# Kernel optimization log

Hardware: AMD Instinct MI355X
Metric: run time of the kernel (lower is better)

## Reference

```python
import jax, jax.numpy as jnp
from jax import lax

D_MODEL = 1024
BATCH = 8
SEQ = 4096
DEPTH = 2
DEC_BATCH = 32
DEC_SEQ = 32
PAST_LEN = 2048

CHUNK = 64
Q_BLOCK = 128
MIX_WIDTH = D_MODEL
FOX_HEADS = 8
FOX_HEAD_DIM = MIX_WIDTH // 2 // FOX_HEADS
FOX_WIDTH = FOX_HEADS * FOX_HEAD_DIM
MLA_HEADS = 4
MLA_NOPE_DIM = 128
MLA_ROPE_DIM = 64
MLA_V_DIM = MIX_WIDTH // 2 // MLA_HEADS
MLA_WIDTH = MLA_HEADS * MLA_V_DIM
MLA_Q_RANK = 256
MLA_KV_RANK = 128
ROPE_THETA = 10000.0
N_MEM = 256
X_HEADS = 4
X_HEAD_DIM = D_MODEL // X_HEADS
D_FF = 4 * D_MODEL
EPS = 1e-6
FORGET_BIAS = 2.0
IN_SPLITS = [FOX_WIDTH, 2 * FOX_WIDTH, 3 * FOX_WIDTH, 3 * FOX_WIDTH + FOX_HEADS,
             3 * FOX_WIDTH + FOX_HEADS + MLA_Q_RANK,
             3 * FOX_WIDTH + FOX_HEADS + MLA_Q_RANK + MLA_KV_RANK]
IN_COLS = 3 * FOX_WIDTH + FOX_HEADS + MLA_Q_RANK + MLA_KV_RANK + MLA_ROPE_DIM


def rmsnorm(x, g):
    xf = x.astype(jnp.float32)
    y = xf * lax.rsqrt(jnp.mean(jnp.square(xf), axis=-1, keepdims=True) + EPS)
    return (y * g.astype(jnp.float32)).astype(x.dtype)


def rope(x, pos):
    half = x.shape[-1] // 2
    inv = ROPE_THETA ** (-jnp.arange(half, dtype=jnp.float32) / half)
    ang = pos.astype(jnp.float32)[:, None] * inv[None, :]
    shape = (1, x.shape[1]) + (1,) * (x.ndim - 3) + (half,)
    cos = jnp.cos(ang).reshape(shape)
    sin = jnp.sin(ang).reshape(shape)
    xf = x.astype(jnp.float32)
    x1, x2 = xf[..., :half], xf[..., half:]
    return jnp.concatenate([x1 * cos - x2 * sin, x2 * cos + x1 * sin], axis=-1).astype(x.dtype)


def attend(q, k, v, q_pos, k_pos, mask_kind, f_q=None, f_k=None):
    scale = q.shape[-1] ** -0.5
    s = jnp.einsum("bqhd,bkhd->bhqk", q, k).astype(jnp.float32) * scale
    if f_q is not None:
        s = s + (jnp.swapaxes(f_q, 1, 2)[:, :, :, None] - jnp.swapaxes(f_k, 1, 2)[:, :, None, :])
    if mask_kind == "frame":
        allowed = k_pos[None, :] <= q_pos[:, None]
    else:
        allowed = (k_pos[None, :] // CHUNK) <= (q_pos[:, None] // CHUNK)
    s = jnp.where(allowed[None, None], s, -jnp.inf)
    p = jax.nn.softmax(s, axis=-1)
    return jnp.einsum("bhqk,bkhd->bqhd", p.astype(v.dtype), v)


def sweep_attention(q, k, v, q_pos, k_pos, mask_kind, f_q=None, f_k=None):
    b, sq, h, _ = q.shape
    if sq % Q_BLOCK != 0:
        return attend(q, k, v, q_pos, k_pos, mask_kind, f_q, f_k)
    nb = sq // Q_BLOCK

    def to_blocks(a):
        return jnp.moveaxis(a.reshape((b, nb, Q_BLOCK) + a.shape[2:]), 1, 0)

    qb = to_blocks(q)
    pb = q_pos.reshape(nb, Q_BLOCK)
    if f_q is None:
        out = lax.map(lambda a: attend(a[0], k, v, a[1], k_pos, mask_kind), (qb, pb))
    else:
        out = lax.map(lambda a: attend(a[0], k, v, a[1], k_pos, mask_kind, a[2], f_k),
                      (qb, pb, to_blocks(f_q)))
    return jnp.moveaxis(out, 0, 1).reshape(b, sq, h, v.shape[-1])


def memory_kv(mem, g, w_mk, w_mv):
    b, n, _ = mem.shape
    m = rmsnorm(mem, g)
    return ((m @ w_mk).reshape(b, n, X_HEADS, X_HEAD_DIM),
            (m @ w_mv).reshape(b, n, X_HEADS, X_HEAD_DIM))


def cross_attention(h, mk, mv, w_xq, w_xo):
    b, s, _ = h.shape
    q = (h @ w_xq).reshape(b, s, X_HEADS, X_HEAD_DIM)
    sc = jnp.einsum("bqhd,bkhd->bhqk", q, mk).astype(jnp.float32) * (X_HEAD_DIM ** -0.5)
    p = jax.nn.softmax(sc, axis=-1)
    o = jnp.einsum("bhqk,bkhd->bqhd", p.astype(mv.dtype), mv)
    return o.reshape(b, s, X_HEADS * X_HEAD_DIM) @ w_xo


def setup_inputs(seed: int = 0) -> dict:
    key = jax.random.key(seed)
    ks = jax.random.split(key, 28)
    f32 = jnp.float32

    def nrm(i, shape, scale=1.0):
        return jax.random.normal(ks[i], shape, f32) * scale

    def gain(i, shape):
        return 1.0 + 0.1 * nrm(i, shape)

    return {
        "x_prompt": nrm(0, (BATCH, SEQ, D_MODEL)),
        "x_sample": nrm(1, (DEC_BATCH, DEC_SEQ, D_MODEL)),
        "mem_prompt": nrm(2, (BATCH, N_MEM, D_MODEL)),
        "cache_fox_k": nrm(3, (DEPTH, DEC_BATCH, PAST_LEN, FOX_HEADS, FOX_HEAD_DIM)),
        "cache_fox_v": nrm(4, (DEPTH, DEC_BATCH, PAST_LEN, FOX_HEADS, FOX_HEAD_DIM)),
        "cache_fox_logf": jax.nn.log_sigmoid(FORGET_BIAS + nrm(5, (DEPTH, DEC_BATCH, PAST_LEN, FOX_HEADS))),
        "cache_mla_ckv": nrm(6, (DEPTH, DEC_BATCH, PAST_LEN, MLA_KV_RANK)),
        "cache_mla_krope": nrm(7, (DEPTH, DEC_BATCH, PAST_LEN, MLA_ROPE_DIM)),
        "cache_mem_k": nrm(8, (DEPTH, DEC_BATCH, N_MEM, X_HEADS, X_HEAD_DIM)),
        "cache_mem_v": nrm(9, (DEPTH, DEC_BATCH, N_MEM, X_HEADS, X_HEAD_DIM)),
        "norm_mix": gain(10, (DEPTH, D_MODEL)),
        "w_in": nrm(11, (DEPTH, D_MODEL, IN_COLS), D_MODEL ** -0.5),
        "b_forget": FORGET_BIAS + 0.1 * nrm(12, (DEPTH, FOX_HEADS)),
        "mla_q_norm": gain(13, (DEPTH, MLA_Q_RANK)),
        "w_uq": nrm(14, (DEPTH, MLA_Q_RANK, MLA_HEADS * (MLA_NOPE_DIM + MLA_ROPE_DIM)), MLA_Q_RANK ** -0.5),
        "mla_kv_norm": gain(15, (DEPTH, MLA_KV_RANK)),
        "w_ukv": nrm(16, (DEPTH, MLA_KV_RANK, MLA_HEADS * (MLA_NOPE_DIM + MLA_V_DIM)), MLA_KV_RANK ** -0.5),
        "w_out": nrm(17, (DEPTH, MIX_WIDTH, D_MODEL), MIX_WIDTH ** -0.5),
        "norm_cross": gain(18, (DEPTH, D_MODEL)),
        "norm_mem": gain(19, (DEPTH, D_MODEL)),
        "w_xq": nrm(20, (DEPTH, D_MODEL, X_HEADS * X_HEAD_DIM), D_MODEL ** -0.5),
        "w_mk": nrm(21, (DEPTH, D_MODEL, X_HEADS * X_HEAD_DIM), D_MODEL ** -0.5),
        "w_mv": nrm(22, (DEPTH, D_MODEL, X_HEADS * X_HEAD_DIM), D_MODEL ** -0.5),
        "w_xo": nrm(23, (DEPTH, X_HEADS * X_HEAD_DIM, D_MODEL), (X_HEADS * X_HEAD_DIM) ** -0.5),
        "norm_mlp": gain(24, (DEPTH, D_MODEL)),
        "w_up": nrm(25, (DEPTH, D_MODEL, D_FF), D_MODEL ** -0.5),
        "w_down": nrm(26, (DEPTH, D_FF, D_MODEL), D_FF ** -0.5),
        "norm_final": gain(27, (D_MODEL,)),
    }


def reference(x_prompt, x_sample, mem_prompt, cache_fox_k, cache_fox_v, cache_fox_logf,
              cache_mla_ckv, cache_mla_krope, cache_mem_k, cache_mem_v,
              norm_mix, w_in, b_forget, mla_q_norm, w_uq, mla_kv_norm, w_ukv, w_out,
              norm_cross, norm_mem, w_xq, w_mk, w_mv, w_xo, norm_mlp, w_up, w_down, norm_final):

    def mixers(h, pos, l, past):
        b, s, _ = h.shape
        z = h @ w_in[l]
        q_f, k_f, v_f, g_f, c_q, c_kv, k_r = jnp.split(z, IN_SPLITS, axis=-1)
        q_f = q_f.reshape(b, s, FOX_HEADS, FOX_HEAD_DIM)
        k_f = k_f.reshape(b, s, FOX_HEADS, FOX_HEAD_DIM)
        v_f = v_f.reshape(b, s, FOX_HEADS, FOX_HEAD_DIM)
        logf = jax.nn.log_sigmoid((g_f + b_forget[l]).astype(jnp.float32))
        c_kv = rmsnorm(c_kv, mla_kv_norm[l])
        k_r = rope(k_r, pos)
        rows = (k_f, v_f, logf, c_kv, k_r)
        if past is None:
            kf, vf, lf, ckv, kr, k_pos = k_f, v_f, logf, c_kv, k_r, pos
        else:
            pk, pv, plf, pckv, pkr = past
            kf = jnp.concatenate([pk, k_f], axis=1)
            vf = jnp.concatenate([pv, v_f], axis=1)
            lf = jnp.concatenate([plf.astype(jnp.float32), logf], axis=1)
            ckv = jnp.concatenate([pckv, c_kv], axis=1)
            kr = jnp.concatenate([pkr, k_r], axis=1)
            k_pos = jnp.arange(pk.shape[1] + s)
        cum = jnp.cumsum(lf, axis=1)
        fox = sweep_attention(q_f, kf, vf, pos, k_pos, "frame", cum[:, -s:], cum)
        sk = ckv.shape[1]
        q_m = (rmsnorm(c_q, mla_q_norm[l]) @ w_uq[l]).reshape(b, s, MLA_HEADS, MLA_NOPE_DIM + MLA_ROPE_DIM)
        q_m = jnp.concatenate([q_m[..., :MLA_NOPE_DIM], rope(q_m[..., MLA_NOPE_DIM:], pos)], axis=-1)
        kv = (ckv @ w_ukv[l]).reshape(b, sk, MLA_HEADS, MLA_NOPE_DIM + MLA_V_DIM)
        k_m = jnp.concatenate([kv[..., :MLA_NOPE_DIM],
                               jnp.broadcast_to(kr[:, :, None, :], (b, sk, MLA_HEADS, MLA_ROPE_DIM))], axis=-1)
        mla = sweep_attention(q_m, k_m, kv[..., MLA_NOPE_DIM:], pos, k_pos, "chunk")
        mixed = jnp.concatenate([fox.reshape(b, s, FOX_WIDTH), mla.reshape(b, s, MLA_WIDTH)], axis=-1)
        return mixed @ w_out[l], rows

    def layer(x, pos, l, past, mk, mv):
        mix, rows = mixers(rmsnorm(x, norm_mix[l]), pos, l, past)
        x = x + mix
        x = x + cross_attention(rmsnorm(x, norm_cross[l]), mk, mv, w_xq[l], w_xo[l])
        hm = rmsnorm(x, norm_mlp[l])
        x = x + jnp.square(jax.nn.relu(hm @ w_up[l])) @ w_down[l]
        return x, rows

    pos_p = jnp.arange(x_prompt.shape[1])
    pos_s = cache_fox_k.shape[2] + jnp.arange(x_sample.shape[1])
    xp, xs = x_prompt, x_sample
    rows_p, rows_s, mk_p, mv_p = [], [], [], []
    for l in range(DEPTH):
        mk, mv = memory_kv(mem_prompt, norm_mem[l], w_mk[l], w_mv[l])
        xp, rp = layer(xp, pos_p, l, None, mk, mv)
        past = (cache_fox_k[l], cache_fox_v[l], cache_fox_logf[l], cache_mla_ckv[l], cache_mla_krope[l])
        xs, rs = layer(xs, pos_s, l, past, cache_mem_k[l], cache_mem_v[l])
        rows_p.append(rp)
        rows_s.append(rs)
        mk_p.append(mk)
        mv_p.append(mv)

    def stack(rows, i):
        return jnp.stack([r[i] for r in rows])

    y_prompt = rmsnorm(xp, norm_final)
    y_sample = rmsnorm(xs, norm_final)
    return (y_prompt, y_sample,
            stack(rows_p, 0), stack(rows_p, 1), stack(rows_p, 2), stack(rows_p, 3), stack(rows_p, 4),
            jnp.stack(mk_p), jnp.stack(mv_p),
            stack(rows_s, 0), stack(rows_s, 1), stack(rows_s, 2), stack(rows_s, 3), stack(rows_s, 4))
```

## Files before the change

kernel.hip:

```cpp
#include <hip/hip_runtime.h>
#include <hip/hip_cooperative_groups.h>
#include <stdint.h>
#include <string.h>
#include <stdio.h>
namespace cg = cooperative_groups;

#ifndef COOP
#define COOP 1
#endif

#ifndef FOX_PF
#define FOX_PF true
#endif
#ifndef MLA_PF
#define MLA_PF true
#endif
#ifndef LB_MIN
#define LB_MIN 2
#endif
#ifndef BM_BIG
#define BM_BIG 256
#endif
#define DI __device__ __forceinline__
typedef unsigned short u16;
typedef short s16x8 __attribute__((ext_vector_type(8)));
typedef short s16x4 __attribute__((ext_vector_type(4)));
typedef __bf16 bfx8 __attribute__((ext_vector_type(8)));
typedef __bf16 bfx2 __attribute__((ext_vector_type(2)));
typedef float f32x16 __attribute__((ext_vector_type(16)));
typedef float f32x4 __attribute__((ext_vector_type(4)));
typedef float f32x2 __attribute__((ext_vector_type(2)));
typedef unsigned u32x4 __attribute__((ext_vector_type(4)));
typedef unsigned u32x2 __attribute__((ext_vector_type(2)));

constexpr int DM = 1024, NB = 8, SEQ = 4096, NL = 2, DB = 32, DS = 32, PAST = 2048;
constexpr int TP = NB * SEQ;
constexpr int TS = DB * DS;
constexpr int TT = TP + TS;
constexpr int SKS = PAST + DS;
constexpr int KROWS = TP + DB * SKS;
constexpr int INC = 1992, INP = 2048;
constexpr int NMEM = 256, MB = NB + DB;
constexpr int DFF = 4096;

constexpr size_t O_Y = 0;
constexpr size_t O_FKP = (size_t)TT * DM;
constexpr size_t O_FVP = O_FKP + (size_t)NL * TP * 512;
constexpr size_t O_FLP = O_FVP + (size_t)NL * TP * 512;
constexpr size_t O_CKP = O_FLP + (size_t)NL * TP * 8;
constexpr size_t O_KRP = O_CKP + (size_t)NL * TP * 128;
constexpr size_t O_MKP = O_KRP + (size_t)NL * TP * 64;
constexpr size_t O_MVP = O_MKP + (size_t)NL * NB * NMEM * 1024;
constexpr size_t O_FKS = O_MVP + (size_t)NL * NB * NMEM * 1024;
constexpr size_t O_FVS = O_FKS + (size_t)NL * TS * 512;
constexpr size_t O_FLS = O_FVS + (size_t)NL * TS * 512;
constexpr size_t O_CKS = O_FLS + (size_t)NL * TS * 8;
constexpr size_t O_KRS = O_CKS + (size_t)NL * TS * 128;
constexpr size_t O_END = O_KRS + (size_t)NL * TS * 64;

constexpr size_t al256(size_t x) { return (x + 255) / 256 * 256; }
constexpr size_t WE_IN = 0;
constexpr size_t WE_UQ = WE_IN + (size_t)INP * 1024;
constexpr size_t WE_UKV = WE_UQ + (size_t)768 * 256;
constexpr size_t WE_OUT = WE_UKV + (size_t)1024 * 128;
constexpr size_t WE_XQ = WE_OUT + (size_t)1024 * 1024;
constexpr size_t WE_MKV = WE_XQ + (size_t)1024 * 1024;
constexpr size_t WE_XO = WE_MKV + (size_t)2048 * 1024;
constexpr size_t WE_UP = WE_XO + (size_t)1024 * 1024;
constexpr size_t WE_DN = WE_UP + (size_t)4096 * 1024;
constexpr size_t WE_LAYER = WE_DN + (size_t)1024 * 4096;
constexpr size_t WS_WT = 0;
constexpr size_t WS_ROPE = al256(WS_WT + WE_LAYER * 2 * NL);
constexpr size_t WS_ACTA = al256(WS_ROPE + (size_t)4096 * 32 * 8);
constexpr size_t WS_QF = al256(WS_ACTA + (size_t)TT * 1024 * 2);
constexpr size_t WS_FOXK = al256(WS_QF + (size_t)TT * 512 * 2);
constexpr size_t WS_FOXV = al256(WS_FOXK + (size_t)KROWS * 512 * 2);
constexpr size_t WS_CUM = al256(WS_FOXV + (size_t)KROWS * 512 * 2);
constexpr size_t WS_ZC = al256(WS_CUM + (size_t)KROWS * 8 * 4);
constexpr size_t WS_CQN = al256(WS_ZC + (size_t)TT * 448 * 4);
constexpr size_t WS_CKV = al256(WS_CQN + (size_t)TT * 256 * 2);
constexpr size_t WS_KROPE = al256(WS_CKV + (size_t)KROWS * 128 * 2);
constexpr size_t WS_MEMK = al256(WS_KROPE + (size_t)KROWS * 64 * 2);
constexpr size_t WS_MEMV = al256(WS_MEMK + (size_t)NL * MB * NMEM * 1024 * 2);
constexpr size_t WS_HMEM = al256(WS_MEMV + (size_t)NL * MB * NMEM * 1024 * 2);
constexpr size_t WS_R1 = al256(WS_HMEM + (size_t)NL * NB * NMEM * 1024 * 2);
constexpr size_t R1_KV = 0;
constexpr size_t R1_QM = al256((size_t)KROWS * 1024 * 2);
constexpr size_t R1_U = 0;
constexpr size_t R1_XQ = 0;
constexpr size_t WS_BAR = al256(WS_R1 + (size_t)TT * 4096 * 2);
constexpr size_t WS_END = al256(WS_BAR + 3456 * 4);
static_assert(R1_QM + (size_t)TT * 768 * 2 <= (size_t)TT * 4096 * 2, "R1 overflow");

constexpr int SMEM_BYTES = 65536;

struct Params {
  const float* in[28];
  float* out;
  char* ws;
  int wv;
  int pad;
};

DI int get_bid() { int t = blockIdx.x; asm volatile("" : "+s"(t)); return t; }
DI int get_nblk() { int t = gridDim.x; asm volatile("" : "+s"(t)); return t; }
DI int lane_id() { return (int)__builtin_amdgcn_mbcnt_hi(~0u, __builtin_amdgcn_mbcnt_lo(~0u, 0u)); }
DI int get_tid(int wv) { int t = (wv << 6) | lane_id(); asm volatile("" : "+v"(t)); return t; }
DI unsigned pk2(float a, float b) { f32x2 v = {a, b}; return __builtin_bit_cast(unsigned, __builtin_convertvector(v, bfx2)); }
DI u16 f2bf(float a) { return (u16)(pk2(a, 0.f) & 0xffffu); }
DI f32x16 mfma(s16x8 a, s16x8 b, f32x16 c) {
  return __builtin_amdgcn_mfma_f32_32x32x16_bf16(__builtin_bit_cast(bfx8, a), __builtin_bit_cast(bfx8, b), c, 0, 0, 0);
}
DI int crow(int i, int h) { return (i & 3) + 8 * (i >> 2) + 4 * h; }
DI float wave_sum(float v) {
#pragma unroll
  for (int m = 32; m >= 1; m >>= 1) v += __shfl_xor(v, m);
  return v;
}
DI float xhalf_max(float v) {
  auto rr = __builtin_amdgcn_permlane32_swap(__float_as_uint(v), __float_as_uint(v), false, false);
  return fmaxf(__uint_as_float(rr[0]), __uint_as_float(rr[1]));
}
DI float xhalf_sum(float v) {
  auto rr = __builtin_amdgcn_permlane32_swap(__float_as_uint(v), __float_as_uint(v), false, false);
  return __uint_as_float(rr[0]) + __uint_as_float(rr[1]);
}
DI int tok_krow(int tok) {
  if (tok < TP) return tok;
  const int s = tok - TP;
  return TP + (s >> 5) * SKS + PAST + (s & 31);
}
DI int tok_pos(int tok) { return tok < TP ? (tok & (SEQ - 1)) : PAST + ((tok - TP) & 31); }

enum { EPI_IN = 0, EPI_MEM, EPI_UQ, EPI_KV, EPI_RESID, EPI_XQ, EPI_UP, EPI_RESID0 };

template <int EPI, int MI>
DI void epilogue(const Params& P, int l, f32x16 (&acc)[MI][2], int mw, int nw, int r, int h) {
  float* out = P.out;
  char* ws = P.ws;
  if constexpr (EPI == EPI_IN) {
    u16* qf = (u16*)(ws + WS_QF);
    u16* fk = (u16*)(ws + WS_FOXK);
    u16* fv = (u16*)(ws + WS_FOXV);
    float* zc = (float*)(ws + WS_ZC);
    const float* bfg = P.in[12] + l * 8;
#pragma unroll
    for (int mi = 0; mi < MI; mi++) {
#pragma unroll
      for (int i = 0; i < 16; i++) {
        const int row = mw + mi * 32 + crow(i, h);
        const int kr = tok_krow(row);
        const bool isp = row < TP;
        const size_t orow = isp ? ((size_t)l * TP + row) : ((size_t)l * TS + (row - TP));
#pragma unroll
        for (int ni = 0; ni < 2; ni++) {
          const int col = nw + ni * 32 + r;
          const float v = acc[mi][ni][i];
          if (col < 512) {
            qf[(size_t)row * 512 + col] = f2bf(v);
          } else if (col < 1024) {
            const int c = col - 512;
            out[(isp ? O_FKP : O_FKS) + orow * 512 + c] = v;
            fk[(size_t)kr * 512 + c] = f2bf(v);
          } else if (col < 1536) {
            const int c = col - 1024;
            out[(isp ? O_FVP : O_FVS) + orow * 512 + c] = v;
            fv[(size_t)kr * 512 + c] = f2bf(v);
          } else if (col < 1544) {
            const int c = col - 1536;
            const float g = v + bfg[c];
            const float ls = fminf(g, 0.f) - __logf(1.f + __expf(-fabsf(g)));
            out[(isp ? O_FLP : O_FLS) + orow * 8 + c] = ls;
          } else if (col < INC) {
            zc[(size_t)row * 448 + (col - 1544)] = v;
          }
        }
      }
    }
  } else if constexpr (EPI == EPI_MEM) {
    u16* mk = (u16*)(ws + WS_MEMK);
    u16* mv = (u16*)(ws + WS_MEMV);
#pragma unroll
    for (int mi = 0; mi < MI; mi++) {
#pragma unroll
      for (int i = 0; i < 16; i++) {
        const int row = mw + mi * 32 + crow(i, h);
#pragma unroll
        for (int ni = 0; ni < 2; ni++) {
          const int col = nw + ni * 32 + r;
          const float v = acc[mi][ni][i];
          const int c = col & 1023;
          const size_t oidx = ((size_t)l * (NB * NMEM) + row) * 1024 + c;
          const size_t bidx = ((size_t)l * (MB * NMEM) + row) * 1024 + c;
          if (col < 1024) { out[O_MKP + oidx] = v; mk[bidx] = f2bf(v); }
          else { out[O_MVP + oidx] = v; mv[bidx] = f2bf(v); }
        }
      }
    }
  } else if constexpr (EPI == EPI_UQ) {
    u16* qm = (u16*)(ws + WS_R1 + R1_QM);
    const f32x2* rt = (const f32x2*)(ws + WS_ROPE);
    const bool isrope = (nw % 192) == 128;
#pragma unroll
    for (int mi = 0; mi < MI; mi++) {
#pragma unroll
      for (int i = 0; i < 16; i++) {
        const int row = mw + mi * 32 + crow(i, h);
        float x1 = acc[mi][0][i], x2 = acc[mi][1][i];
        if (isrope) {
          const f32x2 cs = rt[tok_pos(row) * 32 + r];
          const float o1 = x1 * cs[0] - x2 * cs[1];
          const float o2 = x2 * cs[0] + x1 * cs[1];
          x1 = o1; x2 = o2;
        }
        qm[(size_t)row * 768 + nw + r] = f2bf(x1);
        qm[(size_t)row * 768 + nw + 32 + r] = f2bf(x2);
      }
    }
  } else if constexpr (EPI == EPI_KV || EPI == EPI_XQ || EPI == EPI_UP) {
    u16* dst; int ld;
    if constexpr (EPI == EPI_KV) { dst = (u16*)(ws + WS_R1 + R1_KV); ld = 1024; }
    else if constexpr (EPI == EPI_XQ) { dst = (u16*)(ws + WS_R1 + R1_XQ); ld = 1024; }
    else { dst = (u16*)(ws + WS_R1 + R1_U); ld = DFF; }
#pragma unroll
    for (int mi = 0; mi < MI; mi++) {
#pragma unroll
      for (int i = 0; i < 16; i++) {
        const int row = mw + mi * 32 + crow(i, h);
#pragma unroll
        for (int ni = 0; ni < 2; ni++) {
          float v = acc[mi][ni][i];
          if constexpr (EPI == EPI_UP) { v = fmaxf(v, 0.f); v = v * v; }
          dst[(size_t)row * ld + nw + ni * 32 + r] = f2bf(v);
        }
      }
    }
  } else if constexpr (EPI == EPI_RESID || EPI == EPI_RESID0) {
#pragma unroll
    for (int mi = 0; mi < MI; mi++) {
#pragma unroll
      for (int i = 0; i < 16; i++) {
        const int row = mw + mi * 32 + crow(i, h);
#pragma unroll
        for (int ni = 0; ni < 2; ni++) {
          unsafeAtomicAdd(out + (size_t)row * DM + nw + ni * 32 + r, EPI == EPI_RESID0 ? acc[mi][ni][i] * 0.f : acc[mi][ni][i]);
        }
      }
    }
  }
}

enum { MASK_NONE = 0, MASK_FRAME = 1, MASK_CHUNK = 2 };
struct AttnJob {
  const u16* Q; int ldq;
  const u16* K1; int ldk1;
  const u16* K2; int ldk2;
  const u16* V; int ldv;
  u16* O; int ldo;
  const float* cq;
  const float* ck;
  int nq, Sk, qpos0;
  float scale_log2;
  int wv;
};

template <int DQK, int D1, int DVT, int MASK, bool BIAS, bool PREFETCH, int LDQ, int LDK1, int LDK2, int LDV, int LDO>
DI void attn_block(const AttnJob& J, char* smem) {
  constexpr int KP = DQK * 2 + 16;
  constexpr int VP = DVT * 2;
  constexpr int CV = DVT / 8;
  constexpr int NKK = DQK / 16, NDV = DVT / 32;
  constexpr float LOG2E = 1.4426950408889634f;
  char* Ks = smem;
  char* Vs = smem + 64 * KP;
  float* cks = (float*)(smem + 64 * KP + 64 * VP);
  const int tid = get_tid(J.wv), wave = tid >> 6, lane = tid & 63, r = lane & 31, h = lane >> 5;
  const int wq0 = wave * 32;
  const bool active = wq0 < J.nq;
  const int qi = wq0 + r;
  const int qpos = J.qpos0 + qi;
  const int wqmax = J.qpos0 + wq0 + 31;
  const int qmax = J.qpos0 + J.nq - 1;
  const int ntk = (J.Sk + 63) >> 6;
  int nt = ntk;
  if (MASK != MASK_NONE) { const int t2 = (qmax >> 6) + 1; nt = t2 < ntk ? t2 : ntk; }

  s16x8 qf[NKK];
  {
    const u16* qp = J.Q + (size_t)qi * LDQ + h * 8;
#pragma unroll
    for (int kk = 0; kk < NKK; kk++) {
      if (active) qf[kk] = *(const s16x8*)(qp + kk * 16);
      else { s16x8 z = {0, 0, 0, 0, 0, 0, 0, 0}; qf[kk] = z; }
    }
  }
  float cqv = 0.f;
  if (BIAS) { if (active) cqv = J.cq[(size_t)qi * 8] * LOG2E; }

  f32x16 o[NDV];
#pragma unroll
  for (int d = 0; d < NDV; d++)
#pragma unroll
    for (int i = 0; i < 16; i++) o[d][i] = 0.f;
  float m_run = -1e30f, l_run = 0.f;

  constexpr int CK1 = D1 / 8, CK2 = (DQK - D1) / 8;
  constexpr int RP1 = 256 / CK1, NP1 = 64 / RP1;
  constexpr int RP2 = CK2 ? 256 / (CK2 ? CK2 : 1) : 64, NP2 = CK2 ? 64 / RP2 : 0;
  constexpr int RPV = 256 / CV, NPV = 64 / RPV;
  u32x4 rk1[NP1], rk2[NP2 ? NP2 : 1], rv[NPV];
  float rck = 0.f;
  const int tq = (lane & 15) >> 2, tp = lane & 3, tblk = (lane >> 4) & 1;
  const int vswz = (DVT >= 128) ? tq : (tq >> 1);
  const int r1 = tid / CK1, c1 = tid % CK1;
  const int r2 = CK2 ? tid / (CK2 ? CK2 : 1) : 0, c2 = CK2 ? tid % (CK2 ? CK2 : 1) : 0;
  const int r3 = tid / CV, c3 = tid % CV;
  const unsigned k1o = (unsigned)(r1 * LDK1 + c1 * 8) * 2u;
  const unsigned k2o = (unsigned)(r2 * LDK2 + c2 * 8) * 2u;
  const unsigned vo = (unsigned)(r3 * LDV + c3 * 8) * 2u;
  const int k1so = r1 * KP + c1 * 16;
  const int k2so = r2 * KP + D1 * 2 + c2 * 16;
  const int vsw = (DVT >= 128) ? (r3 & 3) : ((r3 >> 1) & 1);
  const int vso = 64 * KP + r3 * VP + (((c3 >> 2) ^ vsw) * 64) + (c3 & 3) * 16;
  const int vro = 64 * KP + (4 * h + tq) * VP + (16 * tblk + 4 * tp) * 2;
  const int kro = r * KP + h * 16;

  auto load_tile = [&](int j) {
    const int kb = j * 64;
#pragma unroll
    for (int i = 0; i < NP1; i++) {
      u32x4 v = {0u, 0u, 0u, 0u};
      if (kb + r1 + i * RP1 < J.Sk) v = *(const u32x4*)((const char*)(J.K1 + (size_t)(kb + i * RP1) * LDK1) + k1o);
      rk1[i] = v;
    }
#pragma unroll
    for (int i = 0; i < NP2; i++) {
      u32x4 v = {0u, 0u, 0u, 0u};
      if (kb + r2 + i * RP2 < J.Sk) v = *(const u32x4*)((const char*)(J.K2 + (size_t)(kb + i * RP2) * LDK2) + k2o);
      rk2[i] = v;
    }
#pragma unroll
    for (int i = 0; i < NPV; i++) {
      u32x4 v = {0u, 0u, 0u, 0u};
      if (kb + r3 + i * RPV < J.Sk) v = *(const u32x4*)((const char*)(J.V + (size_t)(kb + i * RPV) * LDV) + vo);
      rv[i] = v;
    }
    if (BIAS) {
      if (tid < 64) { const int key = kb + tid; rck = key < J.Sk ? J.ck[(size_t)key * 8] * LOG2E : 0.f; }
    }
  };
  auto store_tile = [&]() {
    int a1 = k1so, a2 = k2so, a3 = vso;
    asm volatile("" : "+v"(a1), "+v"(a2), "+v"(a3));
#pragma unroll
    for (int i = 0; i < NP1; i++) *(u32x4*)(smem + a1 + i * RP1 * KP) = rk1[i];
#pragma unroll
    for (int i = 0; i < NP2; i++) *(u32x4*)(smem + a2 + i * RP2 * KP) = rk2[i];
#pragma unroll
    for (int i = 0; i < NPV; i++) *(u32x4*)(smem + a3 + i * RPV * VP) = rv[i];
    if (BIAS) { if (tid < 64) cks[tid] = rck; }
  };

  if (PREFETCH) load_tile(0);
  for (int j = 0; j < nt; j++) {
    __syncthreads();
    if (!PREFETCH) load_tile(j);
    store_tile();
    __syncthreads();
    if (PREFETCH) { if (j + 1 < nt) load_tile(j + 1); }
    const bool need = active && (MASK == MASK_NONE || j * 64 <= wqmax);
    if (need) {
      int kro_l = kro, vro_l = vro;
      asm volatile("" : "+v"(kro_l), "+v"(vro_l));
      const char* krd = smem + kro_l;
      const bool needmask = (MASK == MASK_FRAME && j * 64 + 63 > J.qpos0 + wq0) || (j * 64 + 63 >= J.Sk);
      const int dq = (MASK == MASK_FRAME ? min(qpos, J.Sk - 1) : J.Sk - 1) - j * 64 - 4 * h;
#pragma unroll
      for (int hb = 0; hb < 2; hb++) {
        if (MASK == MASK_FRAME && j * 64 + hb * 32 > wqmax) continue;
        f32x16 p;
#pragma unroll
        for (int i = 0; i < 16; i++) p[i] = 0.f;
#pragma unroll
        for (int kk = 0; kk < NKK; kk++) {
          const s16x8 kf = *(const s16x8*)(krd + hb * 32 * KP + kk * 32);
          p = mfma(kf, qf[kk], p);
        }
        if (BIAS) {
#pragma unroll
          for (int g = 0; g < 4; g++) {
            const f32x4 c0 = *(const f32x4*)(cks + hb * 32 + 8 * g + 4 * h);
#pragma unroll
            for (int e = 0; e < 4; e++) p[4 * g + e] = fmaf(p[4 * g + e], J.scale_log2, cqv - c0[e]);
          }
        } else {
#pragma unroll
          for (int i = 0; i < 16; i++) p[i] *= J.scale_log2;
        }
        if (needmask) {
#pragma unroll
          for (int i = 0; i < 16; i++) {
            const int cc = (i & 3) + 8 * (i >> 2) + 32 * hb;
            p[i] = (cc <= dq) ? p[i] : -1e30f;
          }
        }
        float mx = p[0];
#pragma unroll
        for (int i = 1; i < 16; i++) mx = fmaxf(mx, p[i]);
        mx = xhalf_max(mx);
        const float m_new = fmaxf(m_run, mx);
        const float alpha = __builtin_amdgcn_exp2f(m_run - m_new);
        m_run = m_new;
        float ps = 0.f;
#pragma unroll
        for (int i = 0; i < 16; i++) { p[i] = __builtin_amdgcn_exp2f(p[i] - m_new); ps += p[i]; }
        l_run = l_run * alpha + ps;
        if (__any(alpha != 1.f)) {
#pragma unroll
          for (int d = 0; d < NDV; d++)
#pragma unroll
            for (int i = 0; i < 16; i++) o[d][i] *= alpha;
        }
        s16x8 pb[2];
        {
          u32x4 w;
          w[0] = pk2(p[0], p[1]); w[1] = pk2(p[2], p[3]); w[2] = pk2(p[4], p[5]); w[3] = pk2(p[6], p[7]);
          pb[0] = __builtin_bit_cast(s16x8, w);
          w[0] = pk2(p[8], p[9]); w[1] = pk2(p[10], p[11]); w[2] = pk2(p[12], p[13]); w[3] = pk2(p[14], p[15]);
          pb[1] = __builtin_bit_cast(s16x8, w);
        }
#pragma unroll
        for (int d = 0; d < NDV; d++) {
          const char* vb = smem + (vro_l + ((d ^ vswz) * 64)) + hb * 32 * VP;
#pragma unroll
          for (int s = 0; s < 2; s++) {
            const s16x4 lo = __builtin_amdgcn_ds_read_tr16_b64_v4i16(
                (__attribute__((address_space(3))) s16x4*)(uintptr_t)(vb + (16 * s) * VP));
            const s16x4 hi = __builtin_amdgcn_ds_read_tr16_b64_v4i16(
                (__attribute__((address_space(3))) s16x4*)(uintptr_t)(vb + (16 * s + 8) * VP));
            const s16x8 vf = __builtin_shufflevector(lo, hi, 0, 1, 2, 3, 4, 5, 6, 7);
            o[d] = mfma(vf, pb[s], o[d]);
          }
        }
      }
    }
  }
  const float lt = xhalf_sum(l_run);
  if (active && qi < J.nq) {
    const float inv = 1.f / lt;
    u16* op = J.O + (size_t)qi * LDO + 4 * h;
#pragma unroll
    for (int d = 0; d < NDV; d++) {
#pragma unroll
      for (int g = 0; g < 4; g++) {
        u32x2 w;
        w[0] = pk2(o[d][4 * g] * inv, o[d][4 * g + 1] * inv);
        w[1] = pk2(o[d][4 * g + 2] * inv, o[d][4 * g + 3] * inv);
        *(u32x2*)(op + d * 32 + 8 * g) = w;
      }
    }
  }
}

template <int NR, bool F32OUT>
DI void rms_rows(const float* __restrict__ xbase, size_t rstride, int nvalid, const float* __restrict__ g, void* dbase, size_t dstride, int lane) {
  f32x4 v[NR][4];
#pragma unroll
  for (int j = 0; j < NR; j++)
#pragma unroll
    for (int i = 0; i < 4; i++) {
      if (j < nvalid) v[j][i] = *(const f32x4*)(xbase + (size_t)j * rstride + i * 256 + lane * 4);
      else { f32x4 z = {0.f, 0.f, 0.f, 0.f}; v[j][i] = z; }
    }
  f32x4 gg[4];
#pragma unroll
  for (int i = 0; i < 4; i++) gg[i] = *(const f32x4*)(g + i * 256 + lane * 4);
#pragma unroll
  for (int j = 0; j < NR; j++) {
    float ss = 0.f;
#pragma unroll
    for (int i = 0; i < 4; i++) ss += v[j][i][0] * v[j][i][0] + v[j][i][1] * v[j][i][1] + v[j][i][2] * v[j][i][2] + v[j][i][3] * v[j][i][3];
    ss = wave_sum(ss);
    const float rs = rsqrtf(ss * (1.f / 1024.f) + 1e-6f);
    if (j < nvalid) {
#pragma unroll
      for (int i = 0; i < 4; i++) {
        if (F32OUT) {
          f32x4 w;
          w[0] = v[j][i][0] * rs * gg[i][0]; w[1] = v[j][i][1] * rs * gg[i][1]; w[2] = v[j][i][2] * rs * gg[i][2]; w[3] = v[j][i][3] * rs * gg[i][3];
          *(f32x4*)((float*)dbase + (size_t)j * dstride + i * 256 + lane * 4) = w;
        } else {
          u32x2 w;
          w[0] = pk2(v[j][i][0] * rs * gg[i][0], v[j][i][1] * rs * gg[i][1]);
          w[1] = pk2(v[j][i][2] * rs * gg[i][2], v[j][i][3] * rs * gg[i][3]);
          *(u32x2*)((u16*)dbase + (size_t)j * dstride + i * 256 + lane * 4) = w;
        }
      }
    }
  }
}

DI void cvt_job(const float* __restrict__ src, u16* __restrict__ dst, int nseg, size_t seglen, size_t sstride, size_t dstride, int wv) {
  const size_t upseg = seglen / 8;
  const size_t total = upseg * nseg;
  const size_t stride = (size_t)get_nblk() * 256;
  for (size_t u0 = (size_t)get_bid() * 256 + get_tid(wv); u0 < total; u0 += 4 * stride) {
    f32x4 a[4], b[4];
    size_t so[4], dd[4];
#pragma unroll
    for (int q = 0; q < 4; q++) {
      const size_t u = u0 + q * stride;
      const size_t uu = u < total ? u : u0;
      const size_t sg = uu / upseg, off = (uu - sg * upseg) * 8;
      so[q] = sg * sstride + off; dd[q] = sg * dstride + off;
      a[q] = *(const f32x4*)(src + so[q]);
      b[q] = *(const f32x4*)(src + so[q] + 4);
    }
#pragma unroll
    for (int q = 0; q < 4; q++) {
      if (u0 + q * stride < total) {
        u32x4 w;
        w[0] = pk2(a[q][0], a[q][1]); w[1] = pk2(a[q][2], a[q][3]); w[2] = pk2(b[q][0], b[q][1]); w[3] = pk2(b[q][2], b[q][3]);
        *(u32x4*)(dst + dd[q]) = w;
      }
    }
  }
}

DI void transpose_job(const float* __restrict__ src, u16* __restrict__ dst, int K, int N, int Npad, int& rot, char* smem, int wv) {
  float* tile = (float*)smem;
  const int tk = K / 64, tn = Npad / 64, ntiles = tk * tn;
  const int G = get_nblk();
// ... 211 lines not shown
    for (int j = 0; j < 16; j++) {
      const int p = p0 + j;
      if (j < ppt && p < npos) {
        float* d = cum + (krow0 + p) * 8;
        *(f32x4*)d = va[j] + pa; *(f32x4*)(d + 4) = vb[j] + pb;
      }
    }
  }
}

template <int EPI, int BM>
DI void gemm_phase(const Params& P, int l, const u16* __restrict__ A, int lda, const u16* __restrict__ Bt, int ldb, int K, int M, int N,
                   char* smem, int& rot) {
  constexpr int MI = BM / 64;
  constexpr int STAGE = (BM + 128) * 64;
  constexpr int NSLOT = 65536 / STAGE;
  constexpr int DEPTH = NSLOT - 1;
  constexpr int GPS = MI + 2;
  constexpr int SM = (BM == 256) ? 4 : 8, SNN = 64 / SM;
  const int tid = get_tid(P.wv), wave = tid >> 6, lane = tid & 63, r = lane & 31, h = lane >> 5;
  const int wm = wave >> 1, wn = wave & 1;
  const int TM = M / BM, TN = N >> 7;
  const int G = get_nblk();
  const int bid = get_bid();
  const bool sup = (G == 512) && ((TN % SNN) == 0) && ((TM % SM) == 0);
  const int SN = TN / SNN;
  const int nunits = sup ? (TM / SM) * SN : TM * TN;
  const int ustep = sup ? 8 : G;
  const int slot8 = bid >> 3;
  int u = sup ? (int)((bid + 8 - (rot & 7)) & 7) : (int)((bid + G - (rot % G)) % G);
  rot += nunits;
  if (u >= nunits) return;
  const int lrow = tid >> 2, lc = tid & 3;
  const int pc = (lc ^ ((tid >> 4) & 3)) * 8;
  const int nk = K >> 5;
  const int sw = (r >> 2) & 3;
  const int xo0 = ((0 + h) ^ sw) * 16, xo1 = ((2 + h) ^ sw) * 16;
  const int aro = (wm * (BM / 2) + r) * 64, bro = BM * 64 + (wn * 64 + r) * 64;
  auto tile_of = [&](int uu, int& m0, int& n0) {
    if (sup) { const int sm = uu / SN, sn = uu - sm * SN; m0 = (sm * SM + (slot8 / SNN)) * BM; n0 = (sn * SNN + (slot8 % SNN)) << 7; }
    else { const int mt = uu / TN; m0 = mt * BM; n0 = (uu - mt * TN) << 7; }
  };
  auto issue = [&](int m0, int n0, int ks, int slot) {
    const u16* ag = A + (size_t)(m0 + lrow) * lda + pc + ks * 32;
    const u16* bg = Bt + (size_t)(n0 + lrow) * ldb + pc + ks * 32;
    char* dst = smem + slot * STAGE + tid * 16;
#pragma unroll
    for (int i = 0; i < MI; i++)
      __builtin_amdgcn_global_load_lds((const unsigned*)(ag + (size_t)i * 64 * lda), (__attribute__((address_space(3))) unsigned*)(dst + i * 4096), 16, 0, 0);
#pragma unroll
    for (int i = 0; i < 2; i++)
      __builtin_amdgcn_global_load_lds((const unsigned*)(bg + (size_t)i * 64 * ldb), (__attribute__((address_space(3))) unsigned*)(dst + BM * 64 + i * 4096), 16, 0, 0);
  };
  int m0, n0;
  tile_of(u, m0, n0);
  int ui = u, ki = 0, mi0 = m0, ni0 = n0;
  bool idone = false;
  int pend = 0;
  unsigned g = 0;
  asm volatile("s_waitcnt vmcnt(0) lgkmcnt(0)" ::: "memory");
  __builtin_amdgcn_s_barrier();
#pragma unroll 1
  for (int s = 0; s < DEPTH; s++) {
    if (!idone) {
      issue(mi0, ni0, ki, (g + pend) % NSLOT);
      pend++;
      if (++ki == nk) { ki = 0; ui += ustep; if (ui < nunits) tile_of(ui, mi0, ni0); else idone = true; }
    }
  }
  while (true) {
    f32x16 acc[MI][2];
#pragma unroll
    for (int a = 0; a < MI; a++)
#pragma unroll
      for (int b = 0; b < 2; b++)
#pragma unroll
        for (int i = 0; i < 16; i++) acc[a][b][i] = 0.f;
#pragma unroll 1
    for (int kt = 0; kt < nk; kt++) {
      if (DEPTH == 3) {
        if (pend >= 3) asm volatile("s_waitcnt vmcnt(8)" ::: "memory");
        else if (pend == 2) asm volatile("s_waitcnt vmcnt(4)" ::: "memory");
        else asm volatile("s_waitcnt vmcnt(0)" ::: "memory");
      } else {
        asm volatile("s_waitcnt vmcnt(0)" ::: "memory");
      }
      asm volatile("s_waitcnt lgkmcnt(0)" ::: "memory");
      __builtin_amdgcn_s_barrier();
      if (DEPTH == 1) pend = 0;
      if (!idone) {
        issue(mi0, ni0, ki, (g + (DEPTH == 1 ? 1 : pend)) % NSLOT);
        if (DEPTH == 1) pend = 1;
        if (++ki == nk) { ki = 0; ui += ustep; if (ui < nunits) tile_of(ui, mi0, ni0); else idone = true; }
      } else {
        if (DEPTH != 1) pend--;
      }
      const char* sb = smem + (g % NSLOT) * STAGE;
      g++;
      {
        s16x8 a[MI], a2[MI];
#pragma unroll
        for (int i = 0; i < MI; i++) { a[i] = *(const s16x8*)(sb + aro + i * 32 * 64 + xo0); a2[i] = *(const s16x8*)(sb + aro + i * 32 * 64 + xo1); }
        const s16x8 b0 = *(const s16x8*)(sb + bro + xo0);
        const s16x8 b1 = *(const s16x8*)(sb + bro + 32 * 64 + xo0);
        const s16x8 b2 = *(const s16x8*)(sb + bro + xo1);
        const s16x8 b3 = *(const s16x8*)(sb + bro + 32 * 64 + xo1);
#pragma unroll
        for (int i = 0; i < MI; i++) { acc[i][0] = mfma(a[i], b0, acc[i][0]); acc[i][1] = mfma(a[i], b1, acc[i][1]); }
#pragma unroll
        for (int i = 0; i < MI; i++) { acc[i][0] = mfma(a2[i], b2, acc[i][0]); acc[i][1] = mfma(a2[i], b3, acc[i][1]); }
      }
    }
    epilogue<EPI, MI>(P, l, acc, m0 + wm * (BM / 2), n0 + wn * 64, r, h);
    u += ustep;
    if (u >= nunits) break;
    tile_of(u, m0, n0);
  }
  asm volatile("s_waitcnt vmcnt(0) lgkmcnt(0)" ::: "memory");
}

DI void phase_attn(const Params& P, int l, char* smem) {
  const u16* qf = (const u16*)(P.ws + WS_QF);
  const u16* fk = (const u16*)(P.ws + WS_FOXK);
  const u16* fv = (const u16*)(P.ws + WS_FOXV);
  const float* cum = (const float*)(P.ws + WS_CUM);
  const u16* qm = (const u16*)(P.ws + WS_R1 + R1_QM);
  const u16* kv = (const u16*)(P.ws + WS_R1 + R1_KV);
  const u16* krp = (const u16*)(P.ws + WS_KROPE);
  u16* mixed = (u16*)(P.ws + WS_ACTA);
  constexpr float LOG2E = 1.4426950408889634f;
  const int total = 384 + 32 * 96;
  for (int t = get_bid(); t < total; t += get_nblk()) {
    bool isfox, issample; int b, hd, qb = 0;
    if (t < 256) { isfox = true; issample = true; b = t >> 3; hd = t & 7; }
    else if (t < 384) { isfox = false; issample = true; const int u = t - 256; b = u >> 2; hd = u & 3; }
    else {
      const int u = t - 384; const int grp = u / 96; int w = u % 96; qb = 31 - grp; issample = false;
      if (w < 32) { isfox = false; b = w >> 2; hd = w & 3; }
      else { w -= 32; isfox = true; b = w >> 3; hd = w & 7; }
    }
    AttnJob J;
    J.wv = P.wv;
    size_t tok0, krow0;
    if (issample) { tok0 = (size_t)TP + (size_t)b * DS; krow0 = (size_t)TP + (size_t)b * SKS; J.nq = DS; J.Sk = SKS; J.qpos0 = PAST; }
    else { tok0 = (size_t)b * SEQ + (size_t)qb * 128; krow0 = (size_t)b * SEQ; J.nq = 128; J.Sk = SEQ; J.qpos0 = qb * 128; }
    if (isfox) {
      J.Q = qf + tok0 * 512 + hd * 64; J.ldq = 512;
      J.K1 = fk + krow0 * 512 + hd * 64; J.ldk1 = 512; J.K2 = J.K1; J.ldk2 = 512;
      J.V = fv + krow0 * 512 + hd * 64; J.ldv = 512;
      J.O = mixed + tok0 * 1024 + hd * 64; J.ldo = 1024;
      J.cq = cum + (krow0 + (size_t)J.qpos0) * 8 + hd;
      J.ck = cum + krow0 * 8 + hd;
      J.scale_log2 = 0.125f * LOG2E;
      attn_block<64, 64, 64, MASK_FRAME, true, FOX_PF, 512, 512, 512, 512, 1024>(J, smem);
    } else {
      J.Q = qm + tok0 * 768 + hd * 192; J.ldq = 768;
      J.K1 = kv + krow0 * 1024 + hd * 256; J.ldk1 = 1024;
      J.K2 = krp + krow0 * 64; J.ldk2 = 64;
      J.V = kv + krow0 * 1024 + hd * 256 + 128; J.ldv = 1024;
      J.O = mixed + tok0 * 1024 + 512 + hd * 128; J.ldo = 1024;
      J.cq = nullptr; J.ck = nullptr;
      J.scale_log2 = 0.07216878364870322f * LOG2E;
      attn_block<192, 128, 128, MASK_CHUNK, false, MLA_PF, 768, 1024, 64, 1024, 1024>(J, smem);
    }
  }
}

DI void phase_cross(const Params& P, int l, char* smem) {
  const u16* xq = (const u16*)(P.ws + WS_R1 + R1_XQ);
  const u16* mk = (const u16*)(P.ws + WS_MEMK) + (size_t)l * MB * NMEM * 1024;
  const u16* mv = (const u16*)(P.ws + WS_MEMV) + (size_t)l * MB * NMEM * 1024;
  u16* xo = (u16*)(P.ws + WS_ACTA);
  constexpr float LOG2E = 1.4426950408889634f;
  const int nsamp = DB * 4 * 2;
  const int total = nsamp + 256 * 4 * 2;
  for (int t = get_bid(); t < total; t += get_nblk()) {
    AttnJob J;
    J.wv = P.wv;
    size_t tok0; int mb, hd, half;
    if (t < nsamp) { const int b = t >> 3; hd = (t >> 1) & 3; half = t & 1; tok0 = (size_t)TP + (size_t)b * DS; mb = NB + b; J.nq = DS; }
    else { const int u = t - nsamp; const int qbk = u >> 3; hd = (u >> 1) & 3; half = u & 1; tok0 = (size_t)qbk * 128; mb = qbk >> 5; J.nq = 128; }
    J.Sk = NMEM; J.qpos0 = 0;
    J.Q = xq + tok0 * 1024 + hd * 256; J.ldq = 1024;
    J.K1 = mk + (size_t)mb * NMEM * 1024 + hd * 256; J.ldk1 = 1024; J.K2 = J.K1; J.ldk2 = 1024;
    J.V = mv + (size_t)mb * NMEM * 1024 + hd * 256 + half * 128; J.ldv = 1024;
    J.O = xo + tok0 * 1024 + hd * 256 + half * 128; J.ldo = 1024;
    J.cq = nullptr; J.ck = nullptr;
    J.scale_log2 = 0.0625f * LOG2E;
    attn_block<256, 256, 128, MASK_NONE, false, false, 1024, 1024, 1024, 1024, 1024>(J, smem);
  }
}

#define XB_TMO      128
#define XB_XCNT(j)  (256  + 64 * (j))
#define XB_XSUB(j)  (1280 + 64 * (j))
#define XB_XGEN(j)  (2304 + 64 * (j))
#define XB_TOP      3328
#define XB_TOPGEN   3392
#define XCD_BAR_WORDS 3456
#define XB_SPIN_CAP (1u << 20)
DI unsigned xb_ld(unsigned* p) { return __hip_atomic_load(p, __ATOMIC_RELAXED, __HIP_MEMORY_SCOPE_AGENT); }
DI unsigned xb_add(unsigned* p, unsigned v) { return __hip_atomic_fetch_add(p, v, __ATOMIC_RELAXED, __HIP_MEMORY_SCOPE_AGENT); }
DI unsigned xb_xcc_id() { return (unsigned)__builtin_amdgcn_s_getreg((3 << 11) | 20) & 0xFu; }
#define XB_SPIN(cond, bar) do { unsigned _sp = 0; while (cond) { __builtin_amdgcn_s_sleep(1); \
    if ((++_sp & 255u) == 0u) { if (xb_ld(&(bar)[XB_TMO])) break; if (_sp > XB_SPIN_CAP) { atomicAdd(&(bar)[XB_TMO], 1u); break; } } } } while (0)
DI void xb_census(unsigned* bar, unsigned x, unsigned& nloc, unsigned& nx) {
  const unsigned G = gridDim.x;
  unsigned sum, cnt, mine, sp = 0u;
  for (;;) {
    sum = 0u; cnt = 0u; mine = 0u;
#pragma unroll
    for (unsigned j = 0; j < 16; ++j) { const unsigned c = xb_ld(&bar[XB_XCNT(j)]); sum += c; cnt += (c > 0u) ? 1u : 0u; mine = (j == x) ? c : mine; }
    if (sum == G) break;
    __builtin_amdgcn_s_sleep(1);
    if ((++sp & 255u) == 0u) { if (xb_ld(&bar[XB_TMO])) break; if (sp > XB_SPIN_CAP) { atomicAdd(&bar[XB_TMO], 1u); break; } }
  }
  nloc = mine > 0u ? mine : 1u; nx = cnt > 0u ? cnt : 1u;
}
DI void xcd_barrier(unsigned* bar, unsigned x, unsigned nloc, unsigned nx, int wv) {
  asm volatile("s_waitcnt vmcnt(0)" ::: "memory");
  __syncthreads();
  if (wv == 0 && lane_id() == 0) {
    __builtin_amdgcn_s_waitcnt(0);
    const unsigned old = xb_add(&bar[XB_XSUB(x)], 1u);
    const unsigned gen = old / nloc;
    if (old + 1u == (gen + 1u) * nloc) {
      __builtin_amdgcn_fence(__ATOMIC_RELEASE, "agent");
      asm volatile("s_waitcnt vmcnt(0)" ::: "memory");
      const unsigned og = xb_add(&bar[XB_TOP], 1u);
      const unsigned tg = og / nx;
      if (og + 1u == (tg + 1u) * nx) xb_add(&bar[XB_TOPGEN], 1u);
      else XB_SPIN(xb_ld(&bar[XB_TOPGEN]) == tg, bar);
      __builtin_amdgcn_fence(__ATOMIC_ACQUIRE, "agent");
      xb_add(&bar[XB_XGEN(x)], 1u);
      asm volatile("s_waitcnt vmcnt(0)" ::: "memory");
    } else {
      XB_SPIN(xb_ld(&bar[XB_XGEN(x)]) == gen, bar);
      __builtin_amdgcn_fence(__ATOMIC_ACQUIRE, "agent");
      asm volatile("s_waitcnt vmcnt(0)" ::: "memory");
    }
  }
  __syncthreads();
}

constexpr int NPHASE = 2 + 13 * NL;

DI void run_phase(const Params& P, int ph, char* smem, bool dup = false) {
  if (ph == 0) { phase_prep(P, smem); return; }
  if (ph == NPHASE - 1) { phase_final(P); return; }
  const int l = (ph - 1) / 13, k = (ph - 1) % 13;
  char* ws = P.ws;
  const u16* actA = (const u16*)(ws + WS_ACTA);
  int rot = 0;
  switch (k) {
    case 0: phase_norm(P, P.in[10] + l * 1024, l); break;
    case 1:
      gemm_phase<EPI_IN, BM_BIG>(P, l, actA, 1024, wt_ptr(P, l, WE_IN), 1024, 1024, TT, INP, smem, rot);
      if (l == 0) {
        for (int l2 = 0; l2 < NL; l2++)
          gemm_phase<EPI_MEM, 128>(P, l2, (const u16*)(ws + WS_HMEM) + (size_t)l2 * NB * NMEM * 1024, 1024, wt_ptr(P, l2, WE_MKV), 1024, 1024,
                              NB * NMEM, 2048, smem, rot);
      }
      break;
    case 2: phase_post(P, l, smem); break;
    case 3:
      gemm_phase<EPI_KV, 128>(P, l, (const u16*)(ws + WS_CKV), 128, wt_ptr(P, l, WE_UKV), 128, 128, KROWS, 1024, smem, rot);
      gemm_phase<EPI_UQ, 128>(P, l, (const u16*)(ws + WS_CQN), 256, wt_ptr(P, l, WE_UQ), 256, 256, TT, 768, smem, rot);
      break;
    case 4: phase_attn(P, l, smem); break;
    case 5: if (dup) gemm_phase<EPI_RESID0, 128>(P, l, actA, 1024, wt_ptr(P, l, WE_OUT), 1024, 1024, TT, 1024, smem, rot); else gemm_phase<EPI_RESID, 128>(P, l, actA, 1024, wt_ptr(P, l, WE_OUT), 1024, 1024, TT, 1024, smem, rot); break;
    case 6: phase_norm(P, P.in[18] + l * 1024, -1); break;
    case 7: gemm_phase<EPI_XQ, 128>(P, l, actA, 1024, wt_ptr(P, l, WE_XQ), 1024, 1024, TT, 1024, smem, rot); break;
    case 8: phase_cross(P, l, smem); break;
    case 9: if (dup) gemm_phase<EPI_RESID0, 128>(P, l, actA, 1024, wt_ptr(P, l, WE_XO), 1024, 1024, TT, 1024, smem, rot); else gemm_phase<EPI_RESID, 128>(P, l, actA, 1024, wt_ptr(P, l, WE_XO), 1024, 1024, TT, 1024, smem, rot); break;
    case 10: phase_norm(P, P.in[24] + l * 1024, -1); break;
    case 11: gemm_phase<EPI_UP, BM_BIG>(P, l, actA, 1024, wt_ptr(P, l, WE_UP), 1024, 1024, TT, DFF, smem, rot); break;
    case 12: if (dup) gemm_phase<EPI_RESID0, 128>(P, l, (const u16*)(ws + WS_R1 + R1_U), DFF, wt_ptr(P, l, WE_DN), DFF, DFF, TT, 1024, smem, rot); else gemm_phase<EPI_RESID, 128>(P, l, (const u16*)(ws + WS_R1 + R1_U), DFF, wt_ptr(P, l, WE_DN), DFF, DFF, TT, 1024, smem, rot); break;
  }
}

__global__ void __launch_bounds__(256, LB_MIN) mega(Params P, int ph_lo, int ph_hi) {
  __shared__ __attribute__((aligned(16))) char smem[SMEM_BYTES];
  cg::grid_group grid = cg::this_grid();
  if (ph_hi > 4096) grid.sync();
  unsigned* bar = (unsigned*)(P.ws + WS_BAR);
  const unsigned xb_x = xb_xcc_id();
  unsigned xb_nloc = 1u, xb_nx = 1u;
  if (threadIdx.x == 0) { (void)xb_add(&bar[XB_XCNT(xb_x)], 1u); xb_census(bar, xb_x, xb_nloc, xb_nx); }
  xb_nloc = __builtin_amdgcn_readfirstlane(xb_nloc);
  xb_nx = __builtin_amdgcn_readfirstlane(xb_nx);
  unsigned xb_pack = xb_nloc | (xb_nx << 16) | (xb_x << 24) | ((unsigned)__builtin_amdgcn_readfirstlane(threadIdx.x >> 6) << 28);
  asm volatile("" : "+s"(xb_pack));
  for (int ph = ph_lo; ph < ph_hi; ph++) {
    Params Q = P;
    unsigned pk = xb_pack;
    asm volatile("" : "+s"(Q.out), "+s"(Q.ws), "+s"(pk));
    Q.wv = (int)(pk >> 28);
    run_phase(Q, ph, smem);
    if (ph + 1 < ph_hi) {
      unsigned pk2 = xb_pack;
      asm volatile("" : "+s"(pk2));
      xcd_barrier((unsigned*)(Q.ws + WS_BAR), (pk2 >> 24) & 0xfu, pk2 & 0xffffu, (pk2 >> 16) & 0xffu, (int)(pk2 >> 28));
    }
  }
}

extern "C" void kernel_launch(void* const* d_in, const int* in_sizes, int n_in, void* d_out, int out_size, void* d_ws,
                              size_t ws_size, hipStream_t stream) {
  static int grid_blocks = 0;
  if (!grid_blocks) {
    int dev = 0, cus = 0, per_cu = 0;
    hipGetDevice(&dev);
    hipDeviceGetAttribute(&cus, hipDeviceAttributeMultiprocessorCount, dev);
    hipOccupancyMaxActiveBlocksPerMultiprocessor(&per_cu, mega, 256, 0);
    if (per_cu < 1) per_cu = 1;
    if (per_cu > 2) per_cu = 2;
    grid_blocks = cus * per_cu;
  }
  if (n_in != 28 || (size_t)out_size != O_END || ws_size < WS_END) {
    fprintf(stderr, "kernel_launch: shape/ws mismatch n_in %d out %d (want %zu) ws %zu (want %zu)\n", n_in, out_size, (size_t)O_END, ws_size, (size_t)WS_END);
    return;
  }
  Params p;
  memset(&p, 0, sizeof(p));
  for (int i = 0; i < 28; i++) p.in[i] = (const float*)d_in[i];
  p.out = (float*)d_out;
  p.ws = (char*)d_ws;
  hipMemsetAsync((char*)d_ws + WS_BAR, 0, XCD_BAR_WORDS * 4, stream);
  int lo = 0, hi = NPHASE;
  void* args[] = {&p, &lo, &hi};
  hipError_t e = hipLaunchCooperativeKernel((void*)mega, dim3(grid_blocks), dim3(256), args, 0, stream);
  if (e != hipSuccess) fprintf(stderr, "cooperative launch failed: %s (grid %d)\n", hipGetErrorString(e), grid_blocks);
}
```

Measured before the change: 6.225 ms.

## Use 128-key tiles for forgetting attention and pack bf16 epilogue stores via DPP

Makes the attention key-tile size a template parameter and sets it to 128 for the forgetting-attention heads, halving the number of tile iterations and the barriers between them. MLA and cross-attention keep 64-key tiles. Separately, the KV/XQ/UP GEMM epilogue swaps values between neighbouring lanes with DPP so each lane writes a packed pair of bf16 values as one 32-bit store instead of two 16-bit stores. Larger tiles raise LDS use and register pressure for the prefetch buffers, which may lower occupancy. Any inner code that still assumes 64-key tiles (mask offsets, V read indexing) would be a correctness risk.

New measurement: 6.210 ms. About the same (-0.2%).

```diff
diff --git a/kernel.hip b/kernel.hip
--- a/kernel.hip
+++ b/kernel.hip
@@ -9,6 +9,9 @@
 #define COOP 1
 #endif
 
+#ifndef FOX_KT
+#define FOX_KT 128
+#endif
 #ifndef FOX_PF
 #define FOX_PF true
 #endif
@@ -222,16 +225,21 @@
     if constexpr (EPI == EPI_KV) { dst = (u16*)(ws + WS_R1 + R1_KV); ld = 1024; }
     else if constexpr (EPI == EPI_XQ) { dst = (u16*)(ws + WS_R1 + R1_XQ); ld = 1024; }
     else { dst = (u16*)(ws + WS_R1 + R1_U); ld = DFF; }
+    const bool odd = r & 1;
+    const int colb = nw + (r & ~1);
 #pragma unroll
     for (int mi = 0; mi < MI; mi++) {
 #pragma unroll
-      for (int i = 0; i < 16; i++) {
-        const int row = mw + mi * 32 + crow(i, h);
+      for (int i = 0; i < 16; i += 2) {
+        const int row = mw + mi * 32 + crow(i, h) + (odd ? 1 : 0);
 #pragma unroll
         for (int ni = 0; ni < 2; ni++) {
-          float v = acc[mi][ni][i];
-          if constexpr (EPI == EPI_UP) { v = fmaxf(v, 0.f); v = v * v; }
-          dst[(size_t)row * ld + nw + ni * 32 + r] = f2bf(v);
+          float v0 = acc[mi][ni][i], v1 = acc[mi][ni][i + 1];
+          if constexpr (EPI == EPI_UP) { v0 = fmaxf(v0, 0.f); v0 = v0 * v0; v1 = fmaxf(v1, 0.f); v1 = v1 * v1; }
+          const float send = odd ? v0 : v1;
+          const float recv = __int_as_float(__builtin_amdgcn_mov_dpp(__float_as_int(send), 0xB1, 0xF, 0xF, true));
+          const unsigned w = odd ? pk2(recv, v1) : pk2(v0, recv);
+          *(unsigned*)(dst + (size_t)row * ld + colb + ni * 32) = w;
         }
       }
     }
@@ -264,7 +272,7 @@
   int wv;
 };
 
-template <int DQK, int D1, int DVT, int MASK, bool BIAS, bool PREFETCH, int LDQ, int LDK1, int LDK2, int LDV, int LDO>
+template <int DQK, int D1, int DVT, int MASK, bool BIAS, bool PREFETCH, int LDQ, int LDK1, int LDK2, int LDV, int LDO, int KT>
 DI void attn_block(const AttnJob& J, char* smem) {
   constexpr int KP = DQK * 2 + 16;
   constexpr int VP = DVT * 2;
@@ -272,8 +280,8 @@
   constexpr int NKK = DQK / 16, NDV = DVT / 32;
   constexpr float LOG2E = 1.4426950408889634f;
   char* Ks = smem;
-  char* Vs = smem + 64 * KP;
-  float* cks = (float*)(smem + 64 * KP + 64 * VP);
+  char* Vs = smem + KT * KP;
+  float* cks = (float*)(smem + KT * KP + KT * VP);
   const int tid = get_tid(J.wv), wave = tid >> 6, lane = tid & 63, r = lane & 31, h = lane >> 5;
   const int wq0 = wave * 32;
   const bool active = wq0 < J.nq;
@@ -281,9 +289,9 @@
   const int qpos = J.qpos0 + qi;
   const int wqmax = J.qpos0 + wq0 + 31;
   const int qmax = J.qpos0 + J.nq - 1;
-  const int ntk = (J.Sk + 63) >> 6;
+  const int ntk = (J.Sk + KT - 1) / KT;
   int nt = ntk;
-  if (MASK != MASK_NONE) { const int t2 = (qmax >> 6) + 1; nt = t2 < ntk ? t2 : ntk; }
+  if (MASK != MASK_NONE) { const int t2 = qmax / KT + 1; nt = t2 < ntk ? t2 : ntk; }
 
   s16x8 qf[NKK];
   {
@@ -305,9 +313,9 @@
   float m_run = -1e30f, l_run = 0.f;
 
   constexpr int CK1 = D1 / 8, CK2 = (DQK - D1) / 8;
-  constexpr int RP1 = 256 / CK1, NP1 = 64 / RP1;
-  constexpr int RP2 = CK2 ? 256 / (CK2 ? CK2 : 1) : 64, NP2 = CK2 ? 64 / RP2 : 0;
-  constexpr int RPV = 256 / CV, NPV = 64 / RPV;
+  constexpr int RP1 = 256 / CK1, NP1 = KT / RP1;
+  constexpr int RP2 = CK2 ? 256 / (CK2 ? CK2 : 1) : 64, NP2 = CK2 ? KT / RP2 : 0;
+  constexpr int RPV = 256 / CV, NPV = KT / RPV;
   u32x4 rk1[NP1], rk2[NP2 ? NP2 : 1], rv[NPV];
   float rck = 0.f;
   const int tq = (lane & 15) >> 2, tp = lane & 3, tblk = (lane >> 4) & 1;
@@ -321,12 +329,12 @@
   const int k1so = r1 * KP + c1 * 16;
   const int k2so = r2 * KP + D1 * 2 + c2 * 16;
   const int vsw = (DVT >= 128) ? (r3 & 3) : ((r3 >> 1) & 1);
-  const int vso = 64 * KP + r3 * VP + (((c3 >> 2) ^ vsw) * 64) + (c3 & 3) * 16;
-  const int vro = 64 * KP + (4 * h + tq) * VP + (16 * tblk + 4 * tp) * 2;
+  const int vso = KT * KP + r3 * VP + (((c3 >> 2) ^ vsw) * 64) + (c3 & 3) * 16;
+  const int vro = KT * KP + (4 * h + tq) * VP + (16 * tblk + 4 * tp) * 2;
   const int kro = r * KP + h * 16;
 
   auto load_tile = [&](int j) {
-    const int kb = j * 64;
+    const int kb = j * KT;
 #pragma unroll
     for (int i = 0; i < NP1; i++) {
       u32x4 v = {0u, 0u, 0u, 0u};
@@ -346,7 +354,7 @@
       rv[i] = v;
     }
     if (BIAS) {
-      if (tid < 64) { const int key = kb + tid; rck = key < J.Sk ? J.ck[(size_t)key * 8] * LOG2E : 0.f; }
+      if (tid < KT) { const int key = kb + tid; rck = key < J.Sk ? J.ck[(size_t)key * 8] * LOG2E : 0.f; }
     }
   };
   auto store_tile = [&]() {
@@ -358,7 +366,7 @@
     for (int i = 0; i < NP2; i++) *(u32x4*)(smem + a2 + i * RP2 * KP) = rk2[i];
 #pragma unroll
     for (int i = 0; i < NPV; i++) *(u32x4*)(smem + a3 + i * RPV * VP) = rv[i];
-    if (BIAS) { if (tid < 64) cks[tid] = rck; }
+    if (BIAS) { if (tid < KT) cks[tid] = rck; }
   };
 
   if (PREFETCH) load_tile(0);
@@ -368,16 +376,16 @@
     store_tile();
     __syncthreads();
     if (PREFETCH) { if (j + 1 < nt) load_tile(j + 1); }
-    const bool need = active && (MASK == MASK_NONE || j * 64 <= wqmax);
+    const bool need = active && (MASK == MASK_NONE || j * KT <= wqmax);
     if (need) {
       int kro_l = kro, vro_l = vro;
       asm volatile("" : "+v"(kro_l), "+v"(vro_l));
       const char* krd = smem + kro_l;
-      const bool needmask = (MASK == MASK_FRAME && j * 64 + 63 > J.qpos0 + wq0) || (j * 64 + 63 >= J.Sk);
-      const int dq = (MASK == MASK_FRAME ? min(qpos, J.Sk - 1) : J.Sk - 1) - j * 64 - 4 * h;
-#pragma unroll
-      for (int hb = 0; hb < 2; hb++) {
-        if (MASK == MASK_FRAME && j * 64 + hb * 32 > wqmax) continue;
+      const bool needmask = (MASK == MASK_FRAME && j * KT + KT - 1 > J.qpos0 + wq0) || (j * KT + KT - 1 >= J.Sk);
+      const int dq = (MASK == MASK_FRAME ? min(qpos, J.Sk - 1) : J.Sk - 1) - j * KT - 4 * h;
+#pragma unroll
+      for (int hb = 0; hb < KT / 32; hb++) {
+        if (MASK == MASK_FRAME && j * KT + hb * 32 > wqmax) continue;
         f32x16 p;
 #pragma unroll
         for (int i = 0; i < 16; i++) p[i] = 0.f;
@@ -895,7 +903,7 @@
       J.cq = cum + (krow0 + (size_t)J.qpos0) * 8 + hd;
       J.ck = cum + krow0 * 8 + hd;
       J.scale_log2 = 0.125f * LOG2E;
-      attn_block<64, 64, 64, MASK_FRAME, true, FOX_PF, 512, 512, 512, 512, 1024>(J, smem);
+      attn_block<64, 64, 64, MASK_FRAME, true, FOX_PF, 512, 512, 512, 512, 1024, FOX_KT>(J, smem);
     } else {
       J.Q = qm + tok0 * 768 + hd * 192; J.ldq = 768;
       J.K1 = kv + krow0 * 1024 + hd * 256; J.ldk1 = 1024;
@@ -904,7 +912,7 @@
       J.O = mixed + tok0 * 1024 + 512 + hd * 128; J.ldo = 1024;
       J.cq = nullptr; J.ck = nullptr;
       J.scale_log2 = 0.07216878364870322f * LOG2E;
-      attn_block<192, 128, 128, MASK_CHUNK, false, MLA_PF, 768, 1024, 64, 1024, 1024>(J, smem);
+      attn_block<192, 128, 128, MASK_CHUNK, false, MLA_PF, 768, 1024, 64, 1024, 1024, 64>(J, smem);
     }
   }
 }
@@ -930,7 +938,7 @@
     J.O = xo + tok0 * 1024 + hd * 256 + half * 128; J.ldo = 1024;
     J.cq = nullptr; J.ck = nullptr;
     J.scale_log2 = 0.0625f * LOG2E;
-    attn_block<256, 256, 128, MASK_NONE, false, false, 1024, 1024, 1024, 1024, 1024>(J, smem);
+    attn_block<256, 256, 128, MASK_NONE, false, false, 1024, 1024, 1024, 1024, 1024, 64>(J, smem);
   }
 }
 
```
